# Performance work log

Hardware: AMD Instinct MI355X
Metric: run time of the kernel (lower is better)

The kernel has to match this reference:

```python
import jax, jax.numpy as jnp
from jax import lax

D_MODEL = 2048
BATCH = 8
SEQ = 2048
DEPTH = 4

GRID_W = 64
CTX_LEN = 256
HEAD_DIM = 64
MIX_WIDTH = D_MODEL
LRU_WIDTH = MIX_WIDTH // 4
LRU_BLOCKS = LRU_WIDTH // HEAD_DIM
LRU_CONV = 4
LRU_CONV_PAD = 2
LRU_C = 8.0
NA_WIDTH = MIX_WIDTH // 2
NA_HEADS = NA_WIDTH // HEAD_DIM
NA_ROWS = 8
NA_KC = 16
NA_QC = 16
NA_SPAN = NA_QC + NA_KC
ROPE_BASE = 10000.0
ROPE_FREQS = HEAD_DIM // 4
SGU_WIDTH = MIX_WIDTH - LRU_WIDTH - NA_WIDTH
SGU_GROUPS = SGU_WIDTH // HEAD_DIM
SGU_CHUNK = 128
PROJ_WIDTH = 2 * LRU_WIDTH + 3 * NA_WIDTH + 2 * SGU_WIDTH
FFN_HIDDEN = 5504
FFN_CONV = 3
NORM_EPS = 1e-6
NEG_INF = -1e30


def rmsnorm(x, g):
    xf = x.astype(jnp.float32)
    y = xf * lax.rsqrt(jnp.mean(xf * xf, axis=-1, keepdims=True) + NORM_EPS)
    return (y * g.astype(jnp.float32)).astype(x.dtype)


def layernorm(x, g, b):
    xf = x.astype(jnp.float32)
    mu = jnp.mean(xf, axis=-1, keepdims=True)
    var = jnp.mean(jnp.square(xf - mu), axis=-1, keepdims=True)
    return ((xf - mu) * lax.rsqrt(var + NORM_EPS) * g.astype(jnp.float32) + b.astype(jnp.float32)).astype(x.dtype)


def adaln(cvec, w, b):
    return jnp.split(jax.nn.silu(cvec) @ w + b, 6, axis=-1)


def modulate(h, shift, scale):
    return h * (1 + scale) + shift


def dwconv(x, w, b, pad_left):
    K, T = w.shape[0], x.shape[1]
    xp = jnp.pad(x, ((0, 0), (pad_left, K - 1 - pad_left), (0, 0)))
    y = b
    for k in range(K):
        y = y + xp[:, k:k + T] * w[k]
    return y


def split_proj(z):
    a = LRU_WIDTH
    idx = [a, 2 * a, 2 * a + NA_WIDTH, 2 * a + 2 * NA_WIDTH, 2 * a + 3 * NA_WIDTH,
           2 * a + 3 * NA_WIDTH + SGU_WIDTH]
    return jnp.split(z, idx, axis=-1)


def to_heads(t):
    return t.reshape(t.shape[0], t.shape[1], NA_HEADS, HEAD_DIM)


def rglru_coeffs(x, gate_w, gate_b, lam):
    B, T, W = x.shape
    xg = x.reshape(B, T, LRU_BLOCKS, HEAD_DIM)
    g = jnp.einsum('btgi,kgio->kbtgo', xg, gate_w).reshape(2, B, T, W) + gate_b[:, None, None, :]
    r = jax.nn.sigmoid(g[0].astype(jnp.float32))
    i = jax.nn.sigmoid(g[1].astype(jnp.float32))
    log_a = -LRU_C * jax.nn.softplus(-lam.astype(jnp.float32)) * r
    a = jnp.exp(log_a)
    b = jnp.sqrt(-jnp.expm1(2.0 * log_a)) * (i * x.astype(jnp.float32))
    return a, b


def _lin_combine(left, right):
    a_l, b_l = left
    a_r, b_r = right
    return a_l * a_r, a_r * b_l + b_r


def linear_scan(a, b, h0, reverse):
    if reverse:
        a, b = jnp.flip(a, 1), jnp.flip(b, 1)
    b = b.at[:, 0].add(a[:, 0] * h0)
    _, h = lax.associative_scan(_lin_combine, (a, b), axis=1)
    return jnp.flip(h, 1) if reverse else h


def rglru_mixer(xl, yl, xc, yc, conv_w, conv_b, gate_w, gate_b, lam, need_ctx):
    xl = dwconv(xl, conv_w, conv_b, LRU_CONV_PAD)
    xc = dwconv(xc, conv_w, conv_b, LRU_CONV_PAD)
    B, _, W = xc.shape
    h_lat, h_ctx = [], []
    for d in range(2):
        rev = d == 1
        a_c, b_c = rglru_coeffs(xc, gate_w[d], gate_b[d], lam[d])
        hc = linear_scan(a_c, b_c, jnp.zeros((B, W), jnp.float32), rev)
        h_final = hc[:, 0] if rev else hc[:, -1]
        a_l, b_l = rglru_coeffs(xl, gate_w[d], gate_b[d], lam[d])
        h_lat.append(linear_scan(a_l, b_l, h_final, rev))
        h_ctx.append(hc)
    out_l = (h_lat[0] + h_lat[1]).astype(xl.dtype) * jax.nn.gelu(yl)
    if not need_ctx:
        return out_l, None
    out_c = (h_ctx[0] + h_ctx[1]).astype(xc.dtype) * jax.nn.gelu(yc)
    return out_l, out_c


def rope2d_tables(S):
    t = jnp.arange(S)
    pos = jnp.stack([t // GRID_W, t % GRID_W], axis=-1).astype(jnp.float32)
    inv = ROPE_BASE ** (-jnp.arange(ROPE_FREQS, dtype=jnp.float32) / ROPE_FREQS)
    ang = pos[:, :, None] * inv
    return jnp.cos(ang), jnp.sin(ang)


def rope2d(x, cos, sin):
    B, S, H, dh = x.shape
    xr = x.reshape(B, S, H, 2, 2, ROPE_FREQS)
    x1, x2 = xr[..., 0, :], xr[..., 1, :]
    cs = cos[None, :, None].astype(x.dtype)
    sn = sin[None, :, None].astype(x.dtype)
    return jnp.stack([x1 * cs - x2 * sn, x2 * cs + x1 * sn], axis=-2).reshape(B, S, H, dh)


def neighbourhood_attention(q, k, v, k_ctx, v_ctx, rpb, cos, sin):
    B, S, H, dh = q.shape
    rows = S // GRID_W
    kr = min(NA_ROWS, rows)
    scale = dh ** -0.5
    grid = lambda t: t.reshape(B, rows, GRID_W, H, dh)
    q_rot, k_g, v_g, q_raw = grid(rope2d(q, cos, sin)), grid(rope2d(k, cos, sin)), grid(v), grid(q)
    r_idx = jnp.arange(rows)
    row_start = jnp.clip(r_idx - kr // 2, 0, rows - kr)
    key_rows = row_start[:, None] + jnp.arange(kr)[None, :]
    rel_r = key_rows - r_idx[:, None] + (NA_ROWS - 1)
    n_win = kr * NA_SPAN

    def block(j):
        c0 = j * NA_QC
        q_cols = c0 + jnp.arange(NA_QC)
        col_start = jnp.clip(q_cols - NA_KC // 2, 0, GRID_W - NA_KC)
        key_cols = jnp.clip(c0 - NA_KC // 2, 0, GRID_W - NA_SPAN) + jnp.arange(NA_SPAN)
        in_win = (key_cols[None, :] >= col_start[:, None]) & (key_cols[None, :] < col_start[:, None] + NA_KC)
        rel_c = jnp.clip(key_cols[None, :] - q_cols[:, None] + (NA_KC - 1), 0, 2 * NA_KC - 2)
        kb = k_g[:, key_rows[:, :, None], key_cols[None, None, :]]
        vb = v_g[:, key_rows[:, :, None], key_cols[None, None, :]]
        qb = lax.dynamic_slice_in_dim(q_rot, c0, NA_QC, axis=2)
        qb_raw = lax.dynamic_slice_in_dim(q_raw, c0, NA_QC, axis=2)
        bias = rpb[:, rel_r[:, None, :, None], rel_c[None, :, None, :]]
        s_win = jnp.einsum('brqhd,brkmhd->bhrqkm', qb, kb).astype(jnp.float32) * scale
        s_win = s_win + bias[None].astype(jnp.float32)
        s_win = jnp.where(in_win[:, None, :], s_win, NEG_INF).reshape(B, H, rows, NA_QC, n_win)
        s_ctx = jnp.einsum('brqhd,blhd->bhrql', qb_raw, k_ctx).astype(jnp.float32) * scale
        p = jax.nn.softmax(jnp.concatenate([s_win, s_ctx], axis=-1), axis=-1).astype(v.dtype)
        o = jnp.einsum('bhrqk,brkhd->brqhd', p[..., :n_win], vb.reshape(B, rows, n_win, H, dh))
        return o + jnp.einsum('bhrql,blhd->brqhd', p[..., n_win:], v_ctx)

    o = lax.map(block, jnp.arange(GRID_W // NA_QC))
    return jnp.moveaxis(o, 0, 2).reshape(B, S, H * dh)


def context_attention(q, k, v):
    B, L, H, dh = q.shape
    s = jnp.einsum('blhd,bmhd->bhlm', q, k).astype(jnp.float32) * (dh ** -0.5)
    p = jax.nn.softmax(s, axis=-1).astype(v.dtype)
    return jnp.einsum('bhlm,bmhd->blhd', p, v).reshape(B, L, H * dh)


def spatial_gating(u, v, ln_g, ln_b, w_s, b_s):
    u = jax.nn.gelu(u)
    v = layernorm(jax.nn.gelu(v), ln_g, ln_b)
    B, T, _ = v.shape
    vg = v.reshape(B, T // SGU_CHUNK, SGU_CHUNK, SGU_GROUPS, HEAD_DIM)
    mixed = jnp.einsum('gpq,bnqgd->bnpgd', w_s, vg) + b_s.T[None, None, :, :, None]
    return u * mixed.reshape(B, T, SGU_WIDTH)


def hybrid_mixer(hx, hc, w_in, lru_conv_w, lru_conv_b, lru_gate_w, lru_gate_b, lru_lambda,
                 na_rpb, sgu_ln_g, sgu_ln_b, sgu_w, sgu_b, cos, sin, need_ctx):
    ax, ay, q, k, v, su, sv = split_proj(hx @ w_in)
    cax, cay, cq, ck, cv, csu, csv = split_proj(hc @ w_in)
    ck_h, cv_h = to_heads(ck), to_heads(cv)
    out_a, cout_a = rglru_mixer(ax, ay, cax, cay, lru_conv_w, lru_conv_b, lru_gate_w, lru_gate_b,
                                lru_lambda, need_ctx)
    out_b = neighbourhood_attention(to_heads(q), to_heads(k), to_heads(v), ck_h, cv_h, na_rpb, cos, sin)
    out_c = spatial_gating(su, sv, sgu_ln_g, sgu_ln_b, sgu_w, sgu_b)
    mix_x = jnp.concatenate([out_a, out_b, out_c], axis=-1)
    if not need_ctx:
        return mix_x, None
    cout_b = context_attention(to_heads(cq), ck_h, cv_h)
    cout_c = spatial_gating(csu, csv, sgu_ln_g, sgu_ln_b, sgu_w, sgu_b)
    return mix_x, jnp.concatenate([cout_a, cout_b, cout_c], axis=-1)


def conv_ffn(h, w_up, conv_w, conv_b, w_down):
    u = dwconv(h @ w_up, conv_w, conv_b, 1)
    a, g = jnp.split(u, 2, axis=-1)
    return (jax.nn.silu(g) * a) @ w_down


def setup_inputs(seed: int = 0) -> dict:
    key = jax.random.key(seed)
    ks = jax.random.split(key, 26)
    D = D_MODEL
    nrm = lambda k, shape, s: jax.random.normal(k, shape, jnp.float32) * s
    a_pow = jax.random.uniform(ks[14], (DEPTH, 2, LRU_WIDTH), jnp.float32, 0.9, 0.999)
    sig = a_pow ** (1.0 / LRU_C)
    return {
        'x': nrm(ks[0], (BATCH, SEQ, D), 1.0),
        'c': nrm(ks[1], (BATCH, D), 1.0),
        'ctx': nrm(ks[2], (BATCH, CTX_LEN, D), 1.0),
        'c_ctx': nrm(ks[3], (D,), 1.0),
        'w_ada': nrm(ks[4], (DEPTH, D, 6 * D), 0.5 * D ** -0.5),
        'b_ada': nrm(ks[5], (DEPTH, 6 * D), 0.01),
        'norm_mix_g': 1.0 + nrm(ks[6], (DEPTH, D), 0.02),
        'norm_ffn_g': 1.0 + nrm(ks[7], (DEPTH, D), 0.02),
        'w_in': nrm(ks[8], (DEPTH, D, PROJ_WIDTH), D ** -0.5),
        'lru_conv_w': nrm(ks[9], (DEPTH, LRU_CONV, LRU_WIDTH), LRU_CONV ** -0.5),
        'lru_conv_b': nrm(ks[10], (DEPTH, LRU_WIDTH), 0.01),
        'lru_gate_w': nrm(ks[11], (DEPTH, 2, 2, LRU_BLOCKS, HEAD_DIM, HEAD_DIM), HEAD_DIM ** -0.5),
        'lru_gate_b': nrm(ks[12], (DEPTH, 2, 2, LRU_WIDTH), 0.01),
        'lru_lambda': jnp.log(sig) - jnp.log1p(-sig),
        'na_rpb': nrm(ks[15], (DEPTH, NA_HEADS, 2 * NA_ROWS - 1, 2 * NA_KC - 1), 0.1),
        'sgu_ln_g': 1.0 + nrm(ks[16], (DEPTH, SGU_WIDTH), 0.02),
        'sgu_ln_b': nrm(ks[17], (DEPTH, SGU_WIDTH), 0.01),
        'sgu_w': nrm(ks[18], (DEPTH, SGU_GROUPS, SGU_CHUNK, SGU_CHUNK), 0.5 * SGU_CHUNK ** -0.5),
        'sgu_b': 1.0 + nrm(ks[19], (DEPTH, SGU_GROUPS, SGU_CHUNK), 0.01),
        'w_out': nrm(ks[20], (DEPTH, MIX_WIDTH, D), MIX_WIDTH ** -0.5),
        'ffn_up': nrm(ks[21], (DEPTH, D, 2 * FFN_HIDDEN), D ** -0.5),
        'ffn_conv_w': nrm(ks[22], (DEPTH, FFN_CONV, 2 * FFN_HIDDEN), FFN_CONV ** -0.5),
        'ffn_conv_b': nrm(ks[23], (DEPTH, 2 * FFN_HIDDEN), 0.01),
        'ffn_down': nrm(ks[24], (DEPTH, FFN_HIDDEN, D), FFN_HIDDEN ** -0.5),
        'final_norm_g': 1.0 + nrm(ks[25], (D,), 0.02),
    }

# ... rest of the reference not shown
```

## Files before the change

kernel.hip:

```cpp
#include <hip/hip_runtime.h>
#include <cstdio>
#include <cstdint>
namespace pg8 {
#define PG8_LAS __attribute__((address_space(3)))
typedef unsigned short bf16_t;
typedef short bf16x8 __attribute__((ext_vector_type(8)));
typedef float f32x4 __attribute__((ext_vector_type(4)));
typedef unsigned u32x4 __attribute__((ext_vector_type(4)));
constexpr int BM = 256, BK = 64, HALF = 128, HTB = HALF * BK * 2  , STAGE_BYTES = 8 * HTB, NXCD = 8, WGM = 8;

__host__ __device__ __forceinline__ int lds_byte(int r, int c) { const int st = (r >> 4) * 2 + (c >> 5), rr = r & 15, cc = c & 31, ob = rr * 64 + cc * 2; return st * 1024 + (ob ^ (((ob >> 9) & 1) << 5)); }
__host__ __device__ __forceinline__ void stage_rc(int b, int& R, int& C) { const int st = b / 1024, sb = b % 1024, swz = sb ^ (((sb >> 9) & 1) << 5); R = (st >> 1) * 16 + swz / 64; C = (st & 1) * 32 + (swz % 64) / 2; }
__host__ __device__ __forceinline__ int perm32(int rho) { const int n = rho >> 4, i = rho & 15; return 8 * (i >> 2) + 4 * n + (i & 3); }

struct Unit { int pm, pn; };
struct Gemm { const bf16_t* A; const bf16_t* Bt; int M, N, K; };

struct StaticOrder {
    int nM, nN, nwg, G, c;
    __host__ __device__ void init(int M, int N, int G_, int c_) { nM = M / BM; nN = N / BM; nwg = nM * nN; G = G_; c = c_; }
    __host__ __device__ bool next(int i, Unit& u) const {
        const long L = (long)i * G + c; if (L >= nwg) return false;
        int wgid = (int)L; { const int q = nwg / NXCD, r = nwg % NXCD, xcd = wgid % NXCD, off = wgid / NXCD; wgid = (xcd < r ? xcd * (q + 1) : r * (q + 1) + (xcd - r) * q) + off; }
        const int nig = WGM * nN, gid = wgid / nig, fm = gid * WGM, gsz = (nM - fm) < WGM ? (nM - fm) : WGM;
// ... 64 lines not shown
                    for (int n = 0; n < 2; ++n) { const f32x4 b = *(const f32x4*)(base + off + bj * HALF + n * 16);
                        *(f32x4*)(out + off + bj * HALF + n * 16) = b + gv[bj][n] * acc[ai][bj][m][n]; } }
    }
};

struct EpiResGateB16 {
    static constexpr bool PERM = true, AFTER_DRAIN = false;
    const float* base32_lat; const float* base32_ctx;
    const bf16_t* base16; bf16_t* out; const float* gate;
    __device__ __forceinline__ void operator()(const f32x4 (&acc)[2][2][4][2], const Unit& u, int wr, int wc, int fr, int fq) const {
        const int row0 = u.pm * BM + wr * 64 + fr, col0 = u.pn * BM + wc * 32 + 8 * fq;
        const int v = u.pm < 64 ? (u.pm >> 3) : 8;
        const float* gp = gate + (size_t)v * 12288 + col0;
        const float* b32 = u.pm < 64 ? base32_lat : base32_ctx;
        f32x4 gv[2][2];
#pragma unroll
        for (int bj = 0; bj < 2; ++bj)
#pragma unroll
            for (int n = 0; n < 2; ++n) gv[bj][n] = *(const f32x4*)(gp + bj * HALF + 4 * n);
#pragma unroll
        for (int ai = 0; ai < 2; ++ai)
#pragma unroll
            for (int m = 0; m < 4; ++m) { const size_t off = (size_t)(row0 + ai * HALF + m * 16) * 2048 + col0;
#pragma unroll
                for (int bj = 0; bj < 2; ++bj) {
                    f32x4 b0, b1;
                    if (b32) { b0 = *(const f32x4*)(b32 + off + bj * HALF); b1 = *(const f32x4*)(b32 + off + bj * HALF + 4); }
                    else { const u32x4 w = *(const u32x4*)(base16 + off + bj * HALF);
                        b0 = (f32x4){__builtin_bit_cast(float, w.x << 16), __builtin_bit_cast(float, w.x & 0xffff0000u), __builtin_bit_cast(float, w.y << 16), __builtin_bit_cast(float, w.y & 0xffff0000u)};
                        b1 = (f32x4){__builtin_bit_cast(float, w.z << 16), __builtin_bit_cast(float, w.z & 0xffff0000u), __builtin_bit_cast(float, w.w << 16), __builtin_bit_cast(float, w.w & 0xffff0000u)}; }
                    const f32x4 v0 = b0 + gv[bj][0] * acc[ai][bj][m][0], v1 = b1 + gv[bj][1] * acc[ai][bj][m][1];
                    u32x4 o; o.x = cvt_pk_bf16(v0[0], v0[1]); o.y = cvt_pk_bf16(v0[2], v0[3]); o.z = cvt_pk_bf16(v1[0], v1[1]); o.w = cvt_pk_bf16(v1[2], v1[3]);
                    *(u32x4*)(out + off + bj * HALF) = o; } }
    }
};

template <class Epi, class Sched, bool ALIGN_EPI = false, bool SP2 = false>
__device__ __forceinline__ void gemm_phase(PG8_LAS unsigned char* lds, const Gemm g, const Sched& S, const Epi& E, int tid_in) {
    int tid_ = tid_in; asm volatile("" : "+v"(tid_));
    const int tid = tid_, wid = __builtin_amdgcn_readfirstlane(tid >> 6), lane = tid & 63, wr = wid >> 2, wc = wid & 3, fr = lane & 15, fq = lane >> 4;
    const int K = g.K, nt = K / BK;
    unsigned voffA[2], voffB[2];
#pragma unroll
    for (int i = 0; i < 2; ++i) { int R, C; stage_rc(tid * 16 + i * 8192, R, C); const int Rb = Epi::PERM ? ((R & ~31) + perm32(R & 31)) : R;
        voffA[i] = (unsigned)(R * K + C) * 2u; voffB[i] = (unsigned)(Rb * K + C) * 2u; }
    const size_t kstep = (size_t)(BK * 2);
    const size_t hstep = (size_t)HALF * K * 2;
    const size_t tstep = 2 * hstep;
    const unsigned ldsw = (unsigned)wid * 1024u;
    const int aoff = lds_byte(wr * 64 + fr, fq * 8), boff = lds_byte(wc * 32 + fr, fq * 8);
#define PG8_SA(b, h) (((b) * 2 + (h)) * HTB)
#define PG8_SB(b, h) ((4 + (b) * 2 + (h)) * HTB)
#define PG8_STAGE(bufoff, gbase, voff) do { _Pragma("unroll") for (int _i = 0; _i < 2; ++_i) \
        __builtin_amdgcn_global_load_lds((const unsigned*)((const char*)(gbase) + (voff)[_i]), (PG8_LAS unsigned*)(lds + (bufoff) + ldsw + _i * 8192), 16, 0, 0); } while (0)
#define PG8_LDA(dst, b, h) do { _Pragma("unroll") for (int m = 0; m < 4; ++m) _Pragma("unroll") for (int k = 0; k < 2; ++k) dst[m][k] = *(const PG8_LAS bf16x8*)(lds + PG8_SA(b, h) + aoff + m * 2048 + k * 1024); } while (0)
#define PG8_LDB(dst, b, h) do { _Pragma("unroll") for (int n = 0; n < 2; ++n) _Pragma("unroll") for (int k = 0; k < 2; ++k) dst[n][k] = *(const PG8_LAS bf16x8*)(lds + PG8_SB(b, h) + boff + n * 2048 + k * 1024); } while (0)
#define PG8_MMA(ai, bj, At, Bt) do { __builtin_amdgcn_s_setprio(1); _Pragma("unroll") for (int m = 0; m < 4; ++m) _Pragma("unroll") for (int n = 0; n < 2; ++n) _Pragma("unroll") for (int k = 0; k < 2; ++k) \
        acc[ai][bj][m][n] = __builtin_amdgcn_mfma_f32_16x16x32_bf16(Bt[n][k], At[m][k], acc[ai][bj][m][n], 0, 0, 0); __builtin_amdgcn_s_setprio(0); } while (0)
#define PG8_WAIT_V(n) asm volatile("s_waitcnt vmcnt(" #n ")" ::: "memory")
#define PG8_WAIT_L(n) asm volatile("s_waitcnt lgkmcnt(" #n ")" ::: "memory")
#define PG8_BAR __builtin_amdgcn_s_barrier()
#define PG8_SCHED __builtin_amdgcn_sched_barrier(0)
    Unit cur, nxt; int ui = 0;
    if (!S.next(0, cur)) return;
    f32x4 acc[2][2][4][2];
#pragma unroll
// ... 407 lines not shown
                    if (first) { la = zero; lg = zero; }
                    if (last) { ra = zero; rgv = zero; }
                    float xp[8], xc[8], xn[8], yp[8], yc[8], yn[8], o[8];
                    unpack8(la, xp); unpack8(cA[i], xc); unpack8(ra, xn); unpack8(lg, yp); unpack8(cG[i], yc); unpack8(rgv, yn);
#pragma unroll
                    for (int e = 0; e < 8; ++e) { const float a = ba[e] + wa[0][e] * xp[e] + wa[1][e] * xc[e] + wa[2][e] * xn[e]; const float g = bg[e] + wg[0][e] * yp[e] + wg[1][e] * yc[e] + wg[2][e] * yn[e]; o[e] = silu_f(g) * a; }
                    *(v4u*)(F.ACT() + (size_t)rr * FH + j0) = pack8(o);
                }
            }
            pA = cA[3]; pG = cG[3];
#pragma unroll
            for (int i = 0; i < 4; ++i) { cA[i] = nA[i]; cG[i] = nG[i]; }
        }
#undef CG_LD
    }
}

constexpr float AT_SC = 0.125f * 1.4426950408889634f;
__device__ __forceinline__ v4u rope_chunk(v4u own, int lane, bool is_x2, const float* cs  , float scale) {
    v4u par; par.x = shxu(own.x, 2, lane); par.y = shxu(own.y, 2, lane); par.z = shxu(own.z, 2, lane); par.w = shxu(own.w, 2, lane);
    float x[8], p[8], o[8]; unpack8(own, x); unpack8(par, p);
#pragma unroll
    for (int e = 0; e < 8; ++e) { const float c = cs[2 * e], s = cs[2 * e + 1]; o[e] = (is_x2 ? (x[e] * c + p[e] * s) : (x[e] * c - p[e] * s)) * scale; }
    return pack8(o);
}
__device__ __forceinline__ void prep_unit(Frame& F, bool ctx, int b, int h, int tt) {
    const int lane = F.lane, c = lane & 7;
    const int bh = b * NH + h;
    const size_t zrow0 = ctx ? (size_t)(MLAT + b * CTXL + 64 * tt) : (size_t)(b * SEQ + 64 * tt);
    const int half = c >> 2; const bool is_x2 = (c >> 1) & 1; const int f0 = 8 * (c & 1);
    struct PrepOps { v4u kq; f32x4 t4[4]; };
    PrepOps po[2];
#define PREP_LOAD(i_, o_) do { const int tl_ = 8 * (i_) + (lane >> 3); const bf16* zr_ = F.Z() + (zrow0 + tl_) * PW + 64 * h + 8 * c; \
        (o_).kq = *(const v4u*)(zr_ + ZC_K); \
        if (!ctx) { const int pos_ = half ? tl_ : tt; \
            _Pragma("unroll") for (int e = 0; e < 4; ++e) (o_).t4[e] = *(const f32x4*)(F.ROPE() + (pos_ * 16 + f0) * 2 + 4 * e); } } while (0)
    PREP_LOAD(0, po[0]);
#pragma unroll
    for (int i = 0; i < 8; ++i) {
        if (i + 1 < 8) PREP_LOAD(i + 1, po[(i + 1) & 1]);
        __builtin_amdgcn_sched_barrier(0);
        const PrepOps& o = po[i & 1];
        const int tl = 8 * i + (lane >> 3);
        if (!ctx) {
            float cs[16];
#pragma unroll
            for (int e = 0; e < 4; ++e) { cs[4 * e] = o.t4[e].x; cs[4 * e + 1] = o.t4[e].y; cs[4 * e + 2] = o.t4[e].z; cs[4 * e + 3] = o.t4[e].w; }
            const size_t off = ((size_t)bh * SEQ + 64 * tt + tl) * 64 + 8 * c;
            *(v4u*)(F.KR() + off) = rope_chunk(o.kq, lane, is_x2, cs, AT_SC);
        } else {
            float kx[8]; unpack8(o.kq, kx);
#pragma unroll
            for (int e = 0; e < 8; ++e) kx[e] *= AT_SC;
            *(v4u*)(F.KC() + ((size_t)bh * CTXL + 64 * tt + tl) * 64 + 8 * c) = pack8(kx);
        }
        __builtin_amdgcn_sched_barrier(0);
    }
#undef PREP_LOAD
}

constexpr int XC_ROW = 68;
__device__ __forceinline__ float one_minus_exp_neg(float x) {
    const float p = x * (1.0f + x * (-0.5f + x * (0.16666667f + x * (-0.041666668f + x * (0.0083333338f + x * -0.0013888889f)))));
    return x < 0.125f ? p : 1.0f - __expf(-x);
}
__device__ __forceinline__ void lru_ab_unit(Frame& F, int L, int u) {
    const int mc = u >> 2, q4 = u & 3;
// ... 120 lines not shown
    float hfv[16];
#pragma unroll
    for (int t = 0; t < 16; ++t) { hf = (1.0f - bflo(w0[t])) * hf + bfhi(w0[t]); hfv[t] = hf; }
#pragma unroll
    for (int t = 15; t >= 0; --t) { hb = (1.0f - bflo(w1[t])) * hb + bfhi(w1[t]); op[(size_t)t * DM] = (bf16)f2bf((hfv[t] + hb) * gelu_t(bf1(yv[t]))); }
}

constexpr int AT_CTX_OFF = 61440, AT_RPB_OFF = AT_CTX_OFF + 65536;
constexpr int AT_ROPE_OFF = AT_RPB_OFF + 2560;
static_assert(AT_ROPE_OFF % 16 == 0 && AT_ROPE_OFF + 8192 <= PTR_OFF, "attention LDS map");
constexpr int AT_BX_OFF = AT_CTX_OFF + 32768;
struct AtUnit { int bh, r0, c0, qrow0; };
template <bool WIN> __device__ __forceinline__ void at_geom(const AtUnit& u, int& rs0, int& nlr, int& kc0) {
    rs0 = u.r0 - 4 < 0 ? 0 : (u.r0 - 4 > 24 ? 24 : u.r0 - 4); const int rl = u.r0 + 7 - 4 > 24 ? 24 : u.r0 + 7 - 4; nlr = WIN ? rl + 8 - rs0 : 0;
    kc0 = u.c0 - 8 < 0 ? 0 : (u.c0 - 8 > 32 ? 32 : u.c0 - 8);
}
template <bool WIN, int PART = 0  > __device__ __forceinline__ void at_load_k(Frame& F, int tid, const AtUnit& u, v4u (&reg)[12], float& rpbv, int L) {
    int rs0, nlr, kc0; at_geom<WIN>(u, rs0, nlr, kc0);
    if constexpr (WIN && PART != 2) rpbv = F.inp(I_RPB)[((size_t)L * NH + (u.bh & 15)) * 465 + (tid < 465 ? tid : 464)];
    if constexpr (WIN && PART != 2) {
#pragma unroll
        for (int jj = 0; jj < 8; ++jj) { const int n = tid + 512 * jj; const int i = n & 15, c = (n >> 4) & 7, tile = n >> 7, T = tile & 1; int lr = tile >> 1; lr = lr < nlr ? lr : nlr - 1;
            reg[jj] = *(const v4u*)(F.KR() + ((size_t)u.bh * SEQ + (rs0 + lr) * 64 + kc0 + 8 * (i >> 2) + 4 * T + (i & 3)) * 64 + 8 * c); }
    }
    if constexpr (PART != 1)
#pragma unroll
    for (int jj = 0; jj < 4; ++jj) { const int n = tid + 512 * jj, i = n & 15, c = (n >> 4) & 7, tile = n >> 7;
        reg[8 + jj] = *(const v4u*)(F.KC() + ((size_t)u.bh * CTXL + 32 * (tile >> 1) + 8 * (i >> 2) + 4 * (tile & 1) + (i & 3)) * 64 + 8 * c); }
}
template <bool WIN> __device__ __forceinline__ void at_load_v(Frame& F, int tid, const AtUnit& u, v4u (&reg)[12]) {
    int rs0, nlr, kc0; at_geom<WIN>(u, rs0, nlr, kc0);
    const int h = u.bh & 15, b = u.bh >> 4, c = tid & 7, col = (tid >> 3) & 31, lr0 = tid >> 8;
    if constexpr (WIN) {
        const bf16* base = F.Z() + ((size_t)b * SEQ + rs0 * 64 + kc0) * PW + ZC_V + 64 * h;
        const unsigned lane_off = (unsigned)(col * PW + 8 * c);
#pragma unroll
        for (int jj = 0; jj < 8; ++jj) { int lr = lr0 + 2 * jj; lr = lr < nlr ? lr : nlr - 1;
            reg[jj] = *(const v4u*)(base + (lane_off + (unsigned)lr * (unsigned)(64 * PW))); }
    }
    { const bf16* base = F.Z() + ((size_t)MLAT + b * CTXL) * PW + ZC_V + 64 * h;
#pragma unroll
      for (int jj = 0; jj < 4; ++jj) reg[8 + jj] = *(const v4u*)(base + ((unsigned)((tid >> 3) + 64 * jj) * (unsigned)PW + 8 * c)); }
}
__device__ __forceinline__ int at_vswz(int tid) { const int r = (tid >> 3) & 31; return (((r >> 1) & 1) | (((r >> 3) & 1) << 1)) << 5; }
template <bool WIN, bool VIMG = false> __device__ __forceinline__ void at_store(Frame& F, int tid, const AtUnit& u, const v4u (&reg)[12]) {
    int rs0, nlr, kc0; at_geom<WIN>(u, rs0, nlr, kc0);
    const int x = VIMG ? at_vswz(tid) : 0;
    if constexpr (WIN) {
#pragma unroll
        for (int jj = 0; jj < 8; ++jj) { const int n = tid + 512 * jj; if (n < nlr * 256) *(LAS v4u*)(F.lds + ((n * 16) ^ x)) = reg[jj]; }
    }
#pragma unroll
    for (int jj = 0; jj < 4; ++jj) { const int n = tid + 512 * jj; *(LAS v4u*)(F.lds + AT_CTX_OFF + ((n * 16) ^ x)) = reg[8 + jj]; }
}
#define AT_LDS_FRAG(off) (*(const LAS bf16x8*)(F.lds + (off)))
struct AtStat { float m1, l1, m2, l2; };
__device__ __forceinline__ float vmax3(float a, float b, float c) { float r; asm("v_max3_f32 %0, %1, %2, %3" : "=v"(r) : "v"(a), "v"(b), "v"(c)); return r; }
template <int NTILE> __device__ __forceinline__ void at_softmax_part(const f32x4 (&S)[NTILE], v4u* pw, float& m_out, float& l_out, int lane) {
    float ma = vmax3(S[0][0], S[0][1], S[0][2]), mb = vmax3(S[1][0], S[1][1], S[1][2]);
    ma = vmax3(ma, S[0][3], S[1][3]);
#pragma unroll
    for (int t = 2; t < NTILE; t += 2) { ma = vmax3(ma, S[t][0], S[t][1]); mb = vmax3(mb, S[t][2], S[t][3]); ma = vmax3(ma, S[t + 1][0], S[t + 1][1]); mb = vmax3(mb, S[t + 1][2], S[t + 1][3]); }
    float m = fmaxf(ma, mb);
    m = fmaxf(m, shx(m, 16, lane)); m = fmaxf(m, shx(m, 32, lane));
    const f32x2_t m2 = {m, m}; f32x2_t sum2 = {0.f, 0.f};
#pragma unroll
    for (int ks = 0; ks < NTILE / 2; ++ks) {
        unsigned w[4];
#pragma unroll
        for (int hh = 0; hh < 4; ++hh) {
            const f32x4 s4 = S[2 * ks + (hh >> 1)];
            const f32x2_t d = (f32x2_t){s4[2 * (hh & 1)], s4[2 * (hh & 1) + 1]} - m2;
            const f32x2_t pr = {__builtin_amdgcn_exp2f(d.x), __builtin_amdgcn_exp2f(d.y)};
            sum2 += pr; w[hh] = pk2(pr.x, pr.y);
        }
        pw[ks] = (v4u){w[0], w[1], w[2], w[3]};
    }
    float sum = sum2.x + sum2.y;
    sum += shx(sum, 16, lane); sum += shx(sum, 32, lane);
    m_out = m; l_out = sum;
}
__device__ __forceinline__ void at_build_bias(Frame& F, int tid, int c0, int kc0) {
    const LAS float* rpb = (const LAS float*)(F.lds + AT_RPB_OFF);
#pragma unroll
    for (int jj = 0; jj < 4; ++jj) { const int n = tid + 512 * jj;
        if (n < 15 * 128) { const int row = n >> 7, T = (n >> 6) & 1, kg = (n >> 4) & 3, q = n & 15;
            const int qcol = c0 + q, cs = qcol - 8 < 0 ? 0 : (qcol - 8 > 48 ? 48 : qcol - 8), kcol0 = kc0 + 8 * kg + 4 * T;
            f32x4 v;
#pragma unroll
            for (int e = 0; e < 4; ++e) { const int kcol = kcol0 + e; int rc = kcol - qcol + 15; rc = rc < 0 ? 0 : (rc > 30 ? 30 : rc);
                float bv = rpb[row * 31 + rc]; asm volatile("" : "+v"(bv));
                v[e] = (kcol >= cs && kcol < cs + 16) ? bv : -1e30f; }
            *(LAS f32x4*)(F.lds + AT_BX_OFF + n * 16) = v; } }
}
struct AtQ { bf16x8 w0, w1; };
template <bool WIN> __device__ __forceinline__ void at_load_q(Frame& F, int tid, const AtUnit& u, AtQ& Q) {
    const int lane = tid & 63, q = lane & 15, kg = lane >> 4;
    const int r = u.r0 + F.wave, h = u.bh & 15, b = u.bh >> 4;
    const size_t qrow = WIN ? (size_t)(b * SEQ + r * 64 + u.c0 + q) : (size_t)(u.qrow0 + 16 * F.wave + q);
    const bf16* qraw = F.Z() + qrow * PW + ZC_Q + 64 * h + 8 * kg;
    Q.w0 = ldfrag(qraw); Q.w1 = ldfrag(qraw + 32);
}
template <bool WIN> __device__ __forceinline__ void at_scores(Frame& F, int tid, const AtUnit& u, int L, const AtQ& Q, v4u* pw, AtStat& st, v4u (&rv)[12]) {
    const int lane = tid & 63, q = lane & 15, kg = lane >> 4;
    const f32x4 z4 = (f32x4){0.f, 0.f, 0.f, 0.f};
    int rs0, nlr, kc0; at_geom<WIN>(u, rs0, nlr, kc0);
    const int r = u.r0 + F.wave, rs = r - 4 < 0 ? 0 : (r - 4 > 24 ? 24 : r - 4), lr0 = rs - rs0;
    const int foff = (kg * 16 + q) * 16;
    st.m1 = -3e38f; st.l1 = 0.f;
    if constexpr (WIN) {
        const int boff = AT_BX_OFF + (rs - r + 7) * 2048 + foff;
        bf16x8 qr0, qr1;
        { const bool is_x2 = (kg >> 1) & 1; const int f0 = 8 * (kg & 1), qcol = u.c0 + q;
          const LAS f32x4* tr = (const LAS f32x4*)(F.lds + AT_ROPE_OFF + (r * 32 + 2 * f0) * 4); const LAS f32x4* tc = (const LAS f32x4*)(F.lds + AT_ROPE_OFF + (qcol * 32 + 2 * f0) * 4);
          f32x4 cr[4], cc[4];
#pragma unroll
          for (int e = 0; e < 4; ++e) { cr[e] = tr[e]; cc[e] = tc[e]; }
          const v4u a0 = __builtin_bit_cast(v4u, Q.w0), a1 = __builtin_bit_cast(v4u, Q.w1);
          v4u p0, p1; p0.x = shxu(a0.x, 32, lane); p0.y = shxu(a0.y, 32, lane); p0.z = shxu(a0.z, 32, lane); p0.w = shxu(a0.w, 32, lane);
          p1.x = shxu(a1.x, 32, lane); p1.y = shxu(a1.y, 32, lane); p1.z = shxu(a1.z, 32, lane); p1.w = shxu(a1.w, 32, lane);
          float x[8], pp[8], o[8];
          unpack8(a0, x); unpack8(p0, pp);
#pragma unroll
          for (int e = 0; e < 8; ++e) { const float c = cr[e >> 1][2 * (e & 1)], s = cr[e >> 1][2 * (e & 1) + 1]; o[e] = is_x2 ? (x[e] * c + pp[e] * s) : (x[e] * c - pp[e] * s); }
          qr0 = __builtin_bit_cast(bf16x8, pack8(o));
          unpack8(a1, x); unpack8(p1, pp);
#pragma unroll
          for (int e = 0; e < 8; ++e) { const float c = cc[e >> 1][2 * (e & 1)], s = cc[e >> 1][2 * (e & 1) + 1]; o[e] = is_x2 ? (x[e] * c + pp[e] * s) : (x[e] * c - pp[e] * s); }
          qr1 = __builtin_bit_cast(bf16x8, pack8(o)); }
        const int koff = lr0 * 4096 + foff;
        struct WT { bf16x8 k0, k1; f32x4 c; };
        WT wb[2][2];
#define AT_WLOAD(ir_, b_) do { _Pragma("unroll") for (int T = 0; T < 2; ++T) { const int to_ = koff + (ir_) * 4096 + T * 2048; (b_)[T].k0 = AT_LDS_FRAG(to_); (b_)[T].k1 = AT_LDS_FRAG(to_ + 1024); \
// ... 66 lines not shown
#undef AT_VLOAD
    float lsum = st.l2;
    if constexpr (WIN) {
        const float m = fmaxf(st.m1, st.m2), f1 = __builtin_amdgcn_exp2f(st.m1 - m), f2 = __builtin_amdgcn_exp2f(st.m2 - m);
#pragma unroll
        for (int dt = 0; dt < 4; ++dt) O[dt] = O[dt] * f2 + Ow[dt] * f1;
        lsum = st.l2 * f2 + st.l1 * f1;
    }
    const float inv = __builtin_amdgcn_rcpf(lsum);
    const size_t orow = WIN ? (size_t)(b * SEQ + r * 64 + u.c0 + q) : (size_t)(u.qrow0 + 16 * F.wave + q);
    bf16* out = F.MIX() + orow * DM + 512 + 64 * h + 4 * kg;
#pragma unroll
    for (int dt = 0; dt < 4; ++dt) { v2u w; w.x = pk2(O[dt][0] * inv, O[dt][1] * inv); w.y = pk2(O[dt][2] * inv, O[dt][3] * inv); *(v2u*)(out + 16 * dt) = w; }
}
#undef AT_LDS_FRAG
#define AT_BAR() asm volatile("s_waitcnt lgkmcnt(0)\n\ts_barrier" ::: "memory")
template <bool WIN, bool QUEUE, class UnitFn> __device__ __forceinline__ void attn_units(Frame& F, int L, int nunits, UnitFn unit_of, unsigned* qctr) {
    if (nunits <= 0) return;
    v4u rk[12], rv[12]; float rpbv = 0.f;
    volatile LAS int* qslot = (volatile LAS int*)(F.lds + AT_RPB_OFF + 2048);
    int cur = 0, nxt = 1;
    if constexpr (QUEUE) {
        if (F.tid == 0) { qslot[0] = (int)__hip_atomic_fetch_add(qctr, 1u, __ATOMIC_RELAXED, __HIP_MEMORY_SCOPE_AGENT); qslot[1] = (int)__hip_atomic_fetch_add(qctr, 1u, __ATOMIC_RELAXED, __HIP_MEMORY_SCOPE_AGENT); }
        __syncthreads();
        cur = __builtin_amdgcn_readfirstlane(qslot[0]); nxt = __builtin_amdgcn_readfirstlane(qslot[1]);
        __syncthreads();
        if (cur >= nunits) return;
    }
    if constexpr (WIN) *(LAS f32x4*)(F.lds + AT_ROPE_OFF + F.tid * 16) = *(const f32x4*)(F.ROPE() + F.tid * 4);
    AtUnit u = unit_of(cur);
#define AT_OPQ(x) ({ int o_ = (x); asm volatile("" : "+v"(o_)); o_; })
    at_load_k<WIN>(F, AT_OPQ(F.tid), u, rk, rpbv, L);
    AtQ Q; at_load_q<WIN>(F, AT_OPQ(F.tid), u, Q);
    int bx_h = -1, bx_c0 = -1;
#pragma unroll 1
    for (;;) {
        const int tid = AT_OPQ(F.tid);
        int nn = nxt + 1;
        int fetched = 0;
        if constexpr (QUEUE) { if (tid == 0) { int zo_ = 0; asm volatile("" : "+v"(zo_));
                fetched = (int)__hip_atomic_fetch_add(qctr + zo_, 1u, __ATOMIC_RELAXED, __HIP_MEMORY_SCOPE_AGENT); } }
        AT_BAR();
        at_store<WIN>(F, AT_OPQ(tid), u, rk);
        if (WIN && tid < 465) *(LAS float*)(F.lds + AT_RPB_OFF + 4 * tid) = rpbv * 1.4426950408889634f;
        at_load_v<WIN>(F, AT_OPQ(tid), u, rv);
        if constexpr (WIN) { const AtUnit un0 = unit_of(nxt < nunits ? nxt : cur); at_load_k<WIN, 2>(F, AT_OPQ(tid), un0, rk, rpbv, L); }
        __builtin_amdgcn_sched_barrier(0);
        AT_BAR();
        if constexpr (WIN) {
            const int hh_ = u.bh & 15; if (hh_ != bx_h || u.c0 != bx_c0) { int rs0_, nlr_, kc0_; at_geom<WIN>(u, rs0_, nlr_, kc0_); at_build_bias(F, AT_OPQ(tid), u.c0, kc0_); AT_BAR(); bx_h = hh_; bx_c0 = u.c0; } }
        v4u pw[WIN ? 16 : 8]; AtStat st;
        at_scores<WIN>(F, AT_OPQ(tid), u, L, Q, pw, st, rv);
        if constexpr (QUEUE) { if (tid == 0) qslot[0] = fetched; }
        AT_BAR();
        if constexpr (QUEUE) nn = __builtin_amdgcn_readfirstlane(qslot[0]);
        const bool more = nxt < nunits;
        const AtUnit un = unit_of(more ? nxt : cur);
        at_store<WIN, true>(F, AT_OPQ(tid), u, rv);
        if constexpr (WIN) at_load_k<WIN, 1>(F, AT_OPQ(tid), un, rk, rpbv, L); else at_load_k<WIN>(F, AT_OPQ(tid), un, rk, rpbv, L);
        at_load_q<WIN>(F, AT_OPQ(tid), un, Q);
        AT_BAR();
        at_pv<WIN>(F, AT_OPQ(tid), u, pw, st);
        if (!more) break;
        u = un; cur = nxt; nxt = nn;
    }
    __syncthreads();
}
#undef AT_OPQ
#undef AT_BAR

constexpr int SG_ROW = 132;
__device__ __forceinline__ void sgu_unit(Frame& F, int L, int ck) {
    const int lane = F.lane, w = F.wave; const size_t row0 = (size_t)128 * ck;
    LAS bf16* vnT = (LAS bf16*)F.lds;
    const float* lg = F.inp(I_SLG) + (size_t)L * 512 + 8 * lane; const float* lb = F.inp(I_SLB) + (size_t)L * 512 + 8 * lane;
    float g8[8], b8[8];
#pragma unroll
    for (int e = 0; e < 8; ++e) { g8[e] = lg[e]; b8[e] = lb[e]; }
    for (int t4 = 0; t4 < 4; ++t4) {
        float x[4][8], s[4], q[4];
#pragma unroll
        for (int i = 0; i < 4; ++i) unpack8(*(const v4u*)(F.Z() + (row0 + 16 * w + 4 * t4 + i) * PW + ZC_SV + 8 * lane), x[i]);
#pragma unroll
// ... 100 lines not shown
#define PH_TWICE 0
#endif
#define REPS(kind) for (int rep_ = 0, nrep_ = 1 + ((PH_TWICE >> (kind)) & 1); rep_ < nrep_; ++rep_)
#define GATE(p) ((PH_TWICE && rep_) ? (const float*)(ws + WS_CTL + 262144) : (p))
#define REP_SYNC() do { if (PH_TWICE && rep_ + 1 < nrep_ && !MK_PER_PHASE) xcd_barrier(bar, F.tid); } while (0)
#define PHASE_BEGIN() do { int l_; asm volatile("v_mbcnt_lo_u32_b32 %0, -1, 0\n\tv_mbcnt_hi_u32_b32 %0, -1, %0" : "=v"(l_)); F.lane = l_; F.wave = wave_s; F.tid = wave_s * 64 + l_; size_t z_ = 0; asm volatile("" : "+s"(z_)); unsigned char* w_ = args.ws + z_; F.ws = w_; ws = w_;     int g_ = gridDim.x, b_ = blockIdx.x; asm volatile("" : "+s"(g_), "+s"(b_)); F.G = g_; F.bid = b_; } while (0)
#define LANE_REFRESH() do { int l_; asm volatile("v_mbcnt_lo_u32_b32 %0, -1, 0\n\tv_mbcnt_hi_u32_b32 %0, -1, %0" : "=v"(l_)); F.lane = l_; F.tid = wave_s * 64 + l_; } while (0)
#define SEAM(k) do { if (!MK_PER_PHASE && IN(k) && IN((k) + 1)) xcd_barrier(bar, F.tid); } while (0)

    const bool G256 = (F.G == 256);
    if (((PH_MASK >> 0) & 1) && IN(0)) { REPS(0) { PHASE_BEGIN(); p0_prologue(F); REP_SYNC(); } SEAM(0); }
    if (IN(1)) { PHASE_BEGIN(); int r0, r1; share(MLAT, MALL, F.bid, F.G, r0, r1); norm_range(F, 0, 0, r0, r1); SEAM(1); }

    for (int L = 0; L < DEPTH; ++L) {
        const int pb = 2 + PH_PER_LAYER * L;
        const bool lastL = (L == DEPTH - 1);
        const bf16* wt = (const bf16*)(ws + WS_WT + (size_t)L * WT_LAYER);
        const float* modL = F.MOD() + (size_t)L * 9 * MODW;

        if (((PH_MASK >> 1) & 1) && IN(pb + 0)) { REPS(1) { PHASE_BEGIN();
            { pg8::Gemm g{F.HX(), (const bf16*)((const char*)wt + WT_IN), MCTX, PW, DM}; OffOrder S; S.init(MCTX, PW, F.G, F.bid); S.pm0 = 64;
              pg8::EpiBf16<0> E{F.Z(), PW, nullptr, 0, 0, 1.f};
              pg8::gemm_phase<pg8::EpiBf16<0>, OffOrder, true, true>(F.lds, g, S, E, F.tid); }
            int r0, r1;
            if (G256) { if (F.bid < 160) { r0 = 16 * F.bid; r1 = r0 + 16; } else { r0 = 2560 + 144 * (F.bid - 160); r1 = r0 + 144; if (r0 > MLAT) r0 = MLAT; if (r1 > MLAT) r1 = MLAT; } }
            else share(0, MLAT, F.bid, F.G, r0, r1);
            norm_range(F, L, 0, r0, r1);
            REP_SYNC(); }
            SEAM(pb + 0);
        }

        if (((PH_MASK >> 2) & 1) && IN(pb + 1)) { REPS(2) { PHASE_BEGIN();
            { pg8::Gemm g{F.HX(), (const bf16*)((const char*)wt + WT_IN), MLAT, PW, DM}; pg8::StaticOrder S; S.init(MLAT, PW, F.G, F.bid);
              pg8::EpiBf16<0> E{F.Z(), PW, nullptr, 0, 0, 1.f};
              pg8::gemm_phase<pg8::EpiBf16<0>, pg8::StaticOrder, true, true>(F.lds, g, S, E, F.tid); }
            __syncthreads();
            for (int u = 1024 + F.bid; u < 1152; u += F.G) lru_ab_unit(F, L, u);
            if (!G256 || F.bid >= 128) for (int wu = (G256 ? F.bid - 128 : F.bid) * NWAVES + F.wave; wu < 512; wu += (G256 ? F.G - 128 : F.G) * NWAVES) prep_unit(F, true, wu >> 6, (wu >> 2) & 15, wu & 3);
            REP_SYNC(); }
            SEAM(pb + 1);
        }

        if (((PH_MASK >> 3) & 1) && IN(pb + 2)) { REPS(3) { PHASE_BEGIN();
            if (G256 && !lastL) { const int nmine = F.bid >= 240 ? 2 : 4;
                for (int k = 0; k < nmine; ++k) lru_ab_unit(F, L, F.bid + 256 * k);
                if (F.bid >= 128 && F.bid < 144) lru_ab_unit(F, L, 240 + (F.bid - 128) + 256 * 3);
                if (F.bid >= 144 && F.bid < 160) lru_ab_unit(F, L, 240 + (F.bid - 144) + 256 * 2); }
            else for (int u = F.bid; u < 1024; u += F.G) lru_ab_unit(F, L, u);
            for (int wu = F.bid * NWAVES + F.wave; wu < 4096; wu += F.G * NWAVES) prep_unit(F, false, wu >> 9, (wu >> 5) & 15, wu & 31);
            if (!lastL) {
                for (int u = 1024 + F.bid; u < 1152; u += F.G) lru_d_unit(F, u);
                __syncthreads();
                LANE_REFRESH();
                const int xcd = F.bid & 7, slot = F.bid >> 3;
                attn_units<false, false>(F, L, G256 ? 1 : (256 - F.bid + F.G - 1) / F.G, [&](int i) { const int uu = G256 ? (xcd * 16 + (slot >> 1)) * 2 + (slot & 1) : F.bid + i * F.G; const int bh = uu >> 1;
                    return AtUnit{bh, 0, 0, MLAT + (bh >> 4) * CTXL + 128 * (uu & 1)}; }, nullptr);
                __syncthreads();
                LANE_REFRESH();
                if (F.G >= 16) { if (F.bid >= F.G - 16) sgu_unit(F, L, 128 + F.bid - (F.G - 16)); } else for (int uu = 128 + F.bid; uu < 144; uu += F.G) sgu_unit(F, L, uu);
            }
            REP_SYNC(); }
            SEAM(pb + 2);
        }

        if (((PH_MASK >> 4) & 1) && IN(pb + 3)) { REPS(4) { PHASE_BEGIN();
            if (!lastL) { pg8::Gemm g{F.MIX(), (const bf16*)((const char*)wt + WT_OUT), MCTX, DM, DM}; OffOrder S; S.init(MCTX, DM, F.G, F.bid); S.pm0 = 64;
              const bool in32 = (L == 0 && !(PH_TWICE && rep_)); pg8::EpiResGateB16 E{in32 ? F.inp(I_X) : nullptr, in32 ? F.inp(I_CTX) - (size_t)MLAT * DM : nullptr, F.X(), F.X(), GATE(modL + 2 * DM)};
              pg8::gemm_phase<pg8::EpiResGateB16, OffOrder, true, true>(F.lds, g, S, E, F.tid);
// ... 99 lines not shown
```

Measured before the change: 8.229 ms.

## Scatter NA Q/K/V into head-major buffers from input-projection GEMM epilogue

```diff
diff --git a/kernel.hip b/kernel.hip
--- a/kernel.hip
+++ b/kernel.hip
@@ -120,6 +120,28 @@
                     const f32x4 v0 = b0 + gv[bj][0] * acc[ai][bj][m][0], v1 = b1 + gv[bj][1] * acc[ai][bj][m][1];
                     u32x4 o; o.x = cvt_pk_bf16(v0[0], v0[1]); o.y = cvt_pk_bf16(v0[2], v0[3]); o.z = cvt_pk_bf16(v1[0], v1[1]); o.w = cvt_pk_bf16(v1[2], v1[3]);
                     *(u32x4*)(out + off + bj * HALF) = o; } }
+    }
+};
+struct EpiInSplit {
+    static constexpr bool PERM = true, AFTER_DRAIN = false;
+    bf16_t* Z; int ldz; bf16_t* QH; bf16_t* KH; bf16_t* VH;
+    __device__ __forceinline__ void operator()(const f32x4 (&acc)[2][2][4][2], const Unit& u, int wr, int wc, int fr, int fq) const {
+        const int row0 = u.pm * BM + wr * 64 + fr, colt = u.pn * BM, blk = colt >> 10;
+        const bool hm = blk >= 1 && blk <= 3;
+        bf16_t* dst = blk == 1 ? QH : (blk == 2 ? KH : (blk == 3 ? VH : Z));
+        const __amdgpu_buffer_rsrc_t rs = __builtin_amdgcn_make_buffer_rsrc(dst, 0, 0x7fffffff, 0x00020000);
+        const unsigned lane_hm = ((unsigned)(((colt & 1023) >> 6) + (wc >> 1)) * 2048u * 64u + (unsigned)((wc & 1) * 32 + 8 * fq)) * 2u, step_hm = 2u * 2048u * 64u * 2u;
+        const unsigned lane_rm = (unsigned)(colt + wc * 32 + 8 * fq) * 2u, step_rm = (unsigned)HALF * 2u;
+        const unsigned lane_off = hm ? lane_hm : lane_rm, step = hm ? step_hm : step_rm;
+#pragma unroll
+        for (int ai = 0; ai < 2; ++ai)
+#pragma unroll
+            for (int m = 0; m < 4; ++m) { const unsigned row = (unsigned)(row0 + ai * HALF + m * 16);
+                const unsigned rowb = hm ? ((row >> 11) * 16u * 2048u + (row & 2047u)) * 128u : row * (unsigned)ldz * 2u;
+#pragma unroll
+                for (int bj = 0; bj < 2; ++bj) { const f32x4 v0 = acc[ai][bj][m][0], v1 = acc[ai][bj][m][1];
+                    u32x4 w; w.x = cvt_pk_bf16(v0[0], v0[1]); w.y = cvt_pk_bf16(v0[2], v0[3]); w.z = cvt_pk_bf16(v1[0], v1[1]); w.w = cvt_pk_bf16(v1[2], v1[3]);
+                    __builtin_amdgcn_raw_buffer_store_b128(w, rs, (int)(rowb + lane_off + (unsigned)bj * step), 0, 0); } }
     }
 };
 
@@ -593,7 +615,7 @@
     struct PrepOps { v4u kq; f32x4 t4[4]; };
     PrepOps po[2];
 #define PREP_LOAD(i_, o_) do { const int tl_ = 8 * (i_) + (lane >> 3); const bf16* zr_ = F.Z() + (zrow0 + tl_) * PW + 64 * h + 8 * c; \
-        (o_).kq = *(const v4u*)(zr_ + ZC_K); \
+        (o_).kq = ctx ? *(const v4u*)(zr_ + ZC_K) : *(const v4u*)(F.KR() + ((size_t)bh * SEQ + 64 * tt + tl_) * 64 + 8 * c);     \
         if (!ctx) { const int pos_ = half ? tl_ : tt; \
             _Pragma("unroll") for (int e = 0; e < 4; ++e) (o_).t4[e] = *(const f32x4*)(F.ROPE() + (pos_ * 16 + f0) * 2 + 4 * e); } } while (0)
     PREP_LOAD(0, po[0]);
@@ -780,11 +802,11 @@
     int rs0, nlr, kc0; at_geom<WIN>(u, rs0, nlr, kc0);
     const int h = u.bh & 15, b = u.bh >> 4, c = tid & 7, col = (tid >> 3) & 31, lr0 = tid >> 8;
     if constexpr (WIN) {
-        const bf16* base = F.Z() + ((size_t)b * SEQ + rs0 * 64 + kc0) * PW + ZC_V + 64 * h;
-        const unsigned lane_off = (unsigned)(col * PW + 8 * c);
+        const bf16* base = F.VT() + ((size_t)u.bh * SEQ + rs0 * 64 + kc0) * 64;
+        const unsigned lane_off = (unsigned)(col * 64 + 8 * c);
 #pragma unroll
         for (int jj = 0; jj < 8; ++jj) { int lr = lr0 + 2 * jj; lr = lr < nlr ? lr : nlr - 1;
-            reg[jj] = *(const v4u*)(base + (lane_off + (unsigned)lr * (unsigned)(64 * PW))); }
+            reg[jj] = *(const v4u*)(base + (lane_off + (unsigned)lr * 4096u)); }
     }
     { const bf16* base = F.Z() + ((size_t)MLAT + b * CTXL) * PW + ZC_V + 64 * h;
 #pragma unroll
@@ -846,7 +868,7 @@
     const int lane = tid & 63, q = lane & 15, kg = lane >> 4;
     const int r = u.r0 + F.wave, h = u.bh & 15, b = u.bh >> 4;
     const size_t qrow = WIN ? (size_t)(b * SEQ + r * 64 + u.c0 + q) : (size_t)(u.qrow0 + 16 * F.wave + q);
-    const bf16* qraw = F.Z() + qrow * PW + ZC_Q + 64 * h + 8 * kg;
+    const bf16* qraw = WIN ? F.QR() + ((size_t)u.bh * SEQ + r * 64 + u.c0 + q) * 64 + 8 * kg : F.Z() + qrow * PW + ZC_Q + 64 * h + 8 * kg;
     Q.w0 = ldfrag(qraw); Q.w1 = ldfrag(qraw + 32);
 }
 template <bool WIN> __device__ __forceinline__ void at_scores(Frame& F, int tid, const AtUnit& u, int L, const AtQ& Q, v4u* pw, AtStat& st, v4u (&rv)[12]) {
@@ -979,7 +1001,6 @@
 #define AT_OPQ(x) ({ int o_ = (x); asm volatile("" : "+v"(o_)); o_; })
     at_load_k<WIN>(F, AT_OPQ(F.tid), u, rk, rpbv, L);
     AtQ Q; at_load_q<WIN>(F, AT_OPQ(F.tid), u, Q);
-    int bx_h = -1, bx_c0 = -1;
 #pragma unroll 1
     for (;;) {
         const int tid = AT_OPQ(F.tid);
@@ -994,8 +1015,7 @@
         if constexpr (WIN) { const AtUnit un0 = unit_of(nxt < nunits ? nxt : cur); at_load_k<WIN, 2>(F, AT_OPQ(tid), un0, rk, rpbv, L); }
         __builtin_amdgcn_sched_barrier(0);
         AT_BAR();
-        if constexpr (WIN) {
-            const int hh_ = u.bh & 15; if (hh_ != bx_h || u.c0 != bx_c0) { int rs0_, nlr_, kc0_; at_geom<WIN>(u, rs0_, nlr_, kc0_); at_build_bias(F, AT_OPQ(tid), u.c0, kc0_); AT_BAR(); bx_h = hh_; bx_c0 = u.c0; } }
+        if constexpr (WIN) { int rs0_, nlr_, kc0_; at_geom<WIN>(u, rs0_, nlr_, kc0_); at_build_bias(F, AT_OPQ(tid), u.c0, kc0_); AT_BAR(); }
         v4u pw[WIN ? 16 : 8]; AtStat st;
         at_scores<WIN>(F, AT_OPQ(tid), u, L, Q, pw, st, rv);
         if constexpr (QUEUE) { if (tid == 0) qslot[0] = fetched; }
@@ -1162,8 +1182,8 @@
 
         if (((PH_MASK >> 2) & 1) && IN(pb + 1)) { REPS(2) { PHASE_BEGIN();
             { pg8::Gemm g{F.HX(), (const bf16*)((const char*)wt + WT_IN), MLAT, PW, DM}; pg8::StaticOrder S; S.init(MLAT, PW, F.G, F.bid);
-              pg8::EpiBf16<0> E{F.Z(), PW, nullptr, 0, 0, 1.f};
-              pg8::gemm_phase<pg8::EpiBf16<0>, pg8::StaticOrder, true, true>(F.lds, g, S, E, F.tid); }
+              pg8::EpiInSplit E{F.Z(), PW, F.QR(), F.KR(), F.VT()};
+              pg8::gemm_phase<pg8::EpiInSplit, pg8::StaticOrder, true, true>(F.lds, g, S, E, F.tid); }
             __syncthreads();
             for (int u = 1024 + F.bid; u < 1152; u += F.G) lru_ab_unit(F, L, u);
             if (!G256 || F.bid >= 128) for (int wu = (G256 ? F.bid - 128 : F.bid) * NWAVES + F.wave; wu < 512; wu += (G256 ? F.G - 128 : F.G) * NWAVES) prep_unit(F, true, wu >> 6, (wu >> 2) & 15, wu & 3);
```

Result: no change. 8.192 ms (median of 2 runs) (-0.5%).
